# Optimization experiments

Measured on AMD Instinct MI355X. Metric: run time of the kernel, lower is better.

## Reference

```python
import math
import jax
import jax.numpy as jnp
from jax import lax

D_MODEL = 2048
BATCH = 4
SEQ = 4096
DEPTH = 4

GRID_W = 64
CTX_LEN = 256
N_MIXERS = 3
N_HYENA = (DEPTH + 2) // 3
N_HGRN = (DEPTH + 1) // 3
N_GLA = DEPTH // 3
N_MOD = 6
FFN_HIDDEN = 256 * (-(-8 * D_MODEL // (3 * 256)))
RMS_EPS = 1e-6
CHUNK = 64

HYENA_ORDER = 2
FILTER_BANDS = 16
FILTER_EMB = 1 + 2 * FILTER_BANDS
FILTER_HIDDEN = 64
HYENA_DECAY_TARGET = 1e-2
HYENA_SHORT_DECAY_PCT = 0.3
HYENA_LONG_DECAY_PCT = 1.5
HYENA_DECAY_MIN = math.log(HYENA_DECAY_TARGET) / HYENA_LONG_DECAY_PCT
HYENA_DECAY_MAX = math.log(HYENA_DECAY_TARGET) / HYENA_SHORT_DECAY_PCT

HGRN_EXPAND = 128
HGRN_HEADS = D_MODEL // HGRN_EXPAND
HGRN_IN_DIM = 5 * D_MODEL

GLA_HEADS = 4
GLA_KEY_DIM = D_MODEL // 2
GLA_VAL_DIM = D_MODEL
GLA_DK = GLA_KEY_DIM // GLA_HEADS
GLA_GATE_RANK = 16
GLA_GATE_NORM = 16.0
GLA_IN_DIM = 2 * GLA_KEY_DIM + 2 * GLA_VAL_DIM + 2 * GLA_GATE_RANK


def rms_norm(x, g):
    xf = x.astype(jnp.float32)
    y = xf * lax.rsqrt(jnp.mean(xf * xf, axis=-1, keepdims=True) + RMS_EPS)
    return (y * g.astype(jnp.float32)).astype(x.dtype)


def head_rms_norm(o, g, n_heads):
    b, l, d = o.shape
    y = rms_norm(o.reshape(b, l, n_heads, d // n_heads), g.reshape(n_heads, d // n_heads))
    return y.reshape(b, l, d)


def modulate(h, shift, scale):
    return h * (1.0 + scale) + shift


def to_heads(a, n_heads):
    b, l, d = a.shape
    return a.reshape(b, l, n_heads, d // n_heads).transpose(0, 2, 1, 3)


def from_heads(a):
    b, h, l, d = a.shape
    return a.transpose(0, 2, 1, 3).reshape(b, l, h * d)


def swiglu(h, w_in, w_out):
    gate, up = jnp.split(h @ w_in, 2, axis=-1)
    return (jax.nn.silu(gate) * up) @ w_out


def short_conv3(u, w, n_rows):
    b, l, ch = u.shape
    r = u.reshape(b, n_rows, l // n_rows, ch)
    p = jnp.pad(r, ((0, 0), (0, 0), (1, 1), (0, 0)))
    y = w[0] * p[:, :, :-2] + w[1] * r + w[2] * p[:, :, 2:]
    return y.reshape(b, l, ch)


def hyena_filters(seq_len, fw1, fb1, ffreq, fw2, fb2, fwout):
    f32 = jnp.float32
    d = fwout.shape[-1] // (2 * HYENA_ORDER)
    pos = jnp.arange(seq_len, dtype=f32)
    t = pos / max(seq_len - 1, 1)
    bands = jnp.arange(1, FILTER_BANDS + 1, dtype=f32)
    ang = (2.0 * math.pi / seq_len) * pos[:, None] * bands[None, :]
    z = jnp.concatenate([t[:, None], jnp.cos(ang), -jnp.sin(ang)], axis=-1)
    hid = jnp.sin(ffreq[0].astype(f32) * (z @ fw1.astype(f32) + fb1.astype(f32)))
    hid = jnp.sin(ffreq[1].astype(f32) * (hid @ fw2.astype(f32) + fb2.astype(f32)))
    h = (hid @ fwout.astype(f32)).reshape(seq_len, 2, HYENA_ORDER, d)
    deltas = jnp.abs(jnp.linspace(HYENA_DECAY_MIN, HYENA_DECAY_MAX, d, dtype=f32))
    h = h * jnp.exp(-t[:, None] * deltas[None, :])[:, None, None, :]
    full = jnp.concatenate(
        [h[:, 0], jnp.zeros((1, HYENA_ORDER, d), f32), h[: seq_len - 1, 1][::-1]], axis=0)
    full = full / jnp.sum(jnp.abs(full), axis=0, keepdims=True)
    return jnp.fft.rfft(full, axis=0)


def fft_long_conv(u, h_freq, skip):
    l = u.shape[1]
    uf = u.astype(jnp.float32)
    y = jnp.fft.irfft(jnp.fft.rfft(uf, n=2 * l, axis=1) * h_freq[None], n=2 * l, axis=1)[:, :l]
    return (y + uf * skip.astype(jnp.float32)).astype(u.dtype)


def hyena_mix(h, n_rows, w_in, conv_w, fw1, fb1, ffreq, fw2, fb2, fwout, fskip, w_out):
    l = h.shape[1]
    v, x1, x2 = jnp.split(short_conv3(h @ w_in, conv_w, n_rows), 3, axis=-1)
    h_freq = hyena_filters(l, fw1, fb1, ffreq, fw2, fb2, fwout)
    z = x1 * fft_long_conv(v, h_freq[:, 0], fskip[0])
    z = x2 * fft_long_conv(z, h_freq[:, 1], fskip[1])
    return z @ w_out


def chunk_gla(q, k, v, g, s0):
    out_dtype = v.dtype
    q, k, v, g = (a.astype(jnp.float32) for a in (q, k, v, g))
    b, nh, l, _ = q.shape
    dv = v.shape[-1]
    n = l // CHUNK

    def to_chunks(a):
        return jnp.moveaxis(a.reshape(b, nh, n, CHUNK, a.shape[-1]), 2, 0)

    mask = jnp.tril(jnp.ones((CHUNK, CHUNK), bool))[:, :, None]

    def step(s, inp):
        qi, ki, vi, gi = inp
        bcum = jnp.cumsum(gi, axis=2)
        diff = bcum[:, :, :, None, :] - bcum[:, :, None, :, :]
        decay = jnp.exp(jnp.where(mask, diff, -jnp.inf))
        att = jnp.einsum('bhtd,bhsd,bhtsd->bhts', qi, ki, decay)
        o = (jnp.einsum('bhts,bhsv->bhtv', att, vi)
             + jnp.einsum('bhtd,bhdv->bhtv', qi * jnp.exp(bcum), s))
        btot = bcum[:, :, -1:, :]
        s_new = (jnp.exp(btot[:, :, 0, :])[..., None] * s
                 + jnp.einsum('bhsd,bhsv->bhdv', ki * jnp.exp(btot - bcum), vi))
        return s_new, o

    s_fin, oc = lax.scan(step, s0, tuple(to_chunks(a) for a in (q, k, v, g)))
    o = jnp.moveaxis(oc, 0, 2).reshape(b, nh, l, dv)
    return o.astype(out_dtype), s_fin


def prefix_scan(ctx_in, lat_in, reverse):
    if reverse:
        ctx_in = tuple(jnp.flip(a, axis=2) for a in ctx_in)
        lat_in = tuple(jnp.flip(a, axis=2) for a in lat_in)
    b, nh, _, dk = ctx_in[0].shape
    s0 = jnp.zeros((b, nh, dk, ctx_in[2].shape[-1]), jnp.float32)
    o_ctx, s_ctx = chunk_gla(*ctx_in, s0)
    o_lat, _ = chunk_gla(*lat_in, s_ctx)
    if reverse:
        o_ctx, o_lat = jnp.flip(o_ctx, axis=2), jnp.flip(o_lat, axis=2)
    return o_ctx, o_lat


def bidir_recurrence(ctx_dirs, lat_dirs):
    oc_f, ol_f = prefix_scan(ctx_dirs[0], lat_dirs[0], False)
    oc_b, ol_b = prefix_scan(ctx_dirs[1], lat_dirs[1], True)
    return from_heads(oc_f + oc_b), from_heads(ol_f + ol_b)


def hgrn2_inputs(h, w_in, lb):
    q, i_in, gate, f_fwd, f_bwd = jnp.split(h @ w_in, 5, axis=-1)
    q = to_heads(jax.nn.silu(q), HGRN_HEADS)
    v = to_heads(i_in, HGRN_HEADS)
    dirs = []
    for f_raw, lb_d in ((f_fwd, lb[0]), (f_bwd, lb[1])):
        log_f = jnp.logaddexp(jnp.log(lb_d),
                              jnp.log1p(-lb_d) + jax.nn.log_sigmoid(f_raw.astype(jnp.float32)))
        dirs.append((q, to_heads(-jnp.expm1(log_f), HGRN_HEADS), v, to_heads(log_f, HGRN_HEADS)))
    return dirs, gate


def hgrn2_mix(h_ctx, h_lat, layer_idx, w_in, lb_logits, onorm_g, w_out):
    lb_cum = jnp.cumsum(jax.nn.softmax(lb_logits.astype(jnp.float32), axis=1), axis=1)
    lb = lb_cum[:, layer_idx] - lb_cum[:, 0]
    ctx_dirs, g_ctx = hgrn2_inputs(h_ctx, w_in, lb)
    lat_dirs, g_lat = hgrn2_inputs(h_lat, w_in, lb)
    o_ctx, o_lat = bidir_recurrence(ctx_dirs, lat_dirs)
    y_ctx = (head_rms_norm(o_ctx, onorm_g, HGRN_HEADS) * jax.nn.silu(g_ctx)) @ w_out
    y_lat = (head_rms_norm(o_lat, onorm_g, HGRN_HEADS) * jax.nn.silu(g_lat)) @ w_out
    return y_ctx, y_lat


def gla_inputs(h, w_in, w_up, b_up):
    k0 = GLA_KEY_DIM
    v0 = 2 * GLA_KEY_DIM
    g0 = v0 + GLA_VAL_DIM
    a0 = g0 + GLA_VAL_DIM
    q, k, v, gate, a_f, a_b = jnp.split(h @ w_in, [k0, v0, g0, a0, a0 + GLA_GATE_RANK], axis=-1)
    q = to_heads(q * GLA_DK ** -0.5, GLA_HEADS)
    k = to_heads(k, GLA_HEADS)
    v = to_heads(v, GLA_HEADS)
    dirs = []
    for dr, a in enumerate((a_f, a_b)):
        log_a = jax.nn.log_sigmoid((a @ w_up[dr] + b_up[dr]).astype(jnp.float32)) / GLA_GATE_NORM
        dirs.append((q, k, v, to_heads(log_a, GLA_HEADS)))
    return dirs, gate


def gla_mix(h_ctx, h_lat, w_in, w_up, b_up, onorm_g, w_out):
    ctx_dirs, g_ctx = gla_inputs(h_ctx, w_in, w_up, b_up)
    lat_dirs, g_lat = gla_inputs(h_lat, w_in, w_up, b_up)
    o_ctx, o_lat = bidir_recurrence(ctx_dirs, lat_dirs)
    y_ctx = (head_rms_norm(o_ctx, onorm_g, GLA_HEADS) * jax.nn.silu(g_ctx)) @ w_out
    y_lat = (head_rms_norm(o_lat, onorm_g, GLA_HEADS) * jax.nn.silu(g_lat)) @ w_out
    return y_ctx, y_lat


def setup_inputs(seed: int = 0) -> dict:
    key = jax.random.key(seed)
    keys = iter(jax.random.split(key, 40))

    def nrm(shape, scale):
        return jax.random.normal(next(keys), shape, jnp.float32) * scale

    d = D_MODEL
    return {
        'x': nrm((BATCH, SEQ, d), 1.0),
        'c': nrm((BATCH, d), 1.0),
        'ctx': nrm((BATCH, CTX_LEN, d), 1.0),
        'c_ctx': nrm((d,), 1.0),
        'w_mod': nrm((DEPTH, d, N_MOD * d), 0.5 * d ** -0.5),
        'b_mod': nrm((DEPTH, N_MOD * d), 0.01),
        'norm1_g': 1.0 + nrm((DEPTH, d), 0.01),
        'norm2_g': 1.0 + nrm((DEPTH, d), 0.01),
        'w_ffn_in': nrm((DEPTH, d, 2 * FFN_HIDDEN), d ** -0.5),
        'w_ffn_out': nrm((DEPTH, FFN_HIDDEN, d), FFN_HIDDEN ** -0.5),
        'final_g': 1.0 + nrm((d,), 0.01),
        'hy_w_in': nrm((N_HYENA, d, 3 * d), d ** -0.5),
        'hy_conv_w': nrm((N_HYENA, 3, 3 * d), 3 ** -0.5),
        'hy_fw1': nrm((N_HYENA, FILTER_EMB, FILTER_HIDDEN), FILTER_EMB ** -0.5),
        'hy_fb1': nrm((N_HYENA, FILTER_HIDDEN), 0.1),
        'hy_ffreq': 1.0 + nrm((N_HYENA, 2, FILTER_HIDDEN), 0.1),
        'hy_fw2': nrm((N_HYENA, FILTER_HIDDEN, FILTER_HIDDEN), FILTER_HIDDEN ** -0.5),
        'hy_fb2': nrm((N_HYENA, FILTER_HIDDEN), 0.1),
        'hy_fwout': nrm((N_HYENA, FILTER_HIDDEN, 2 * HYENA_ORDER * d), FILTER_HIDDEN ** -0.5),
        'hy_fskip': nrm((N_HYENA, HYENA_ORDER, d), 0.1),
        'hy_w_out': nrm((N_HYENA, d, d), d ** -0.5),
        'hg_w_in': nrm((N_HGRN, d, HGRN_IN_DIM), d ** -0.5),
        'hg_lb_logits': nrm((2, DEPTH, d), 0.1),
        'hg_onorm_g': 1.0 + nrm((N_HGRN, d), 0.01),
        'hg_w_out': nrm((N_HGRN, d, d), d ** -0.5),
        'gla_w_in': nrm((N_GLA, d, GLA_IN_DIM), d ** -0.5),
        'gla_w_up': nrm((N_GLA, 2, GLA_GATE_RANK, GLA_KEY_DIM), GLA_GATE_RANK ** -0.5),
        'gla_b_up': nrm((N_GLA, 2, GLA_KEY_DIM), 0.1),
        'gla_onorm_g': 1.0 + nrm((N_GLA, GLA_VAL_DIM), 0.01),
        'gla_w_out': nrm((N_GLA, GLA_VAL_DIM, d), GLA_VAL_DIM ** -0.5),
    }


def reference(x, c, ctx, c_ctx, w_mod, b_mod, norm1_g, norm2_g, w_ffn_in, w_ffn_out, final_g,
              hy_w_in, hy_conv_w, hy_fw1, hy_fb1, hy_ffreq, hy_fw2, hy_fb2, hy_fwout, hy_fskip,
              hy_w_out, hg_w_in, hg_lb_logits, hg_onorm_g, hg_w_out,
              gla_w_in, gla_w_up, gla_b_up, gla_onorm_g, gla_w_out):
    rows = x.shape[1] // GRID_W
# ... rest of the reference not shown
```

## Files before the change

### kernel.hip

```cpp
#ifdef HOST_EMU
#include "emu.h"
#else
#include <hip/hip_runtime.h>
#include <cstdio>
#endif

#ifndef MK_PER_PHASE
#define MK_PER_PHASE 0
#endif

#ifndef DBG_ONLY
#define DBG_ONLY (-1)
#endif
#ifndef DBG_MASK
#define DBG_MASK 0
#endif
#define DBG(n) (DBG_ONLY < 0 || DBG_ONLY == (n) || ((DBG_MASK >> (n)) & 1))
#ifndef PROBE_MASK
#define PROBE_MASK 0
#endif
#define REPS(b) (((PROBE_MASK >> (b)) & 1) ? 2 : 1)
#define DI __device__ __forceinline__
typedef unsigned short bf16_t;
typedef short bf16x8 __attribute__((ext_vector_type(8)));
// ... 481 lines not shown
    const float* in[30]; float* out; unsigned char* ws;
    DI const float* x() const { return in[0]; }
    DI bf16_t* X() const { return (bf16_t*)(ws + WS_X); }
    DI bf16_t* HN() const { return (bf16_t*)(ws + WS_HN); }
    DI bf16_t* U() const { return (bf16_t*)(ws + WS_U); }
    DI float* O2() const { return (float*)(ws + WS_O2); }
    DI bf16_t* O4() const { return (bf16_t*)(ws + WS_O2); }
    DI bf16_t* Z2T() const { return (bf16_t*)(ws + WS_O2); }
    DI float* GA() const { return (float*)(ws + WS_GA); }
    DI float* MODV(int l) const { return (float*)(ws + WS_MODV) + (size_t)l * 5 * NMOD * D; }
    DI float* LB() const { return (float*)(ws + WS_LB); }
    DI float* HID2L(int j) const { return (float*)(ws + WS_HID2L) + (size_t)j * SEQ * 64; }
    DI float* HID2C(int j) const { return (float*)(ws + WS_HID2C) + (size_t)j * CL * 64; }
};

DI void transpose_weight(const float* src, bf16_t* dst, int K, int Nsrc, int Ndst, int mode, float* tile  ) {
    const int tid = tidx(), nkt = K / 64, nnt = Ndst / 256, ntiles = nkt * nnt;
    const int kk = tid >> 6, n4 = tid & 63;
    f32x4 r[8];
#define TW_LOAD(tix_) do { const int kt_ = (tix_) % nkt, nt_ = (tix_) / nkt; int sc_ = nt_ * 256 + 4 * n4; \
        if (mode == 1) sc_ = (4 * n4 < 128) ? 128 * nt_ + 4 * n4 : FF + 128 * nt_ + (4 * n4 - 128); \
        _Pragma("unroll") for (int i = 0; i < 8; ++i) r[i] = (sc_ < Nsrc) ? *(const f32x4*)(src + (size_t)(kt_ * 64 + kk + 8 * i) * Nsrc + sc_) : (f32x4){0.f, 0.f, 0.f, 0.f}; } while (0)
    int tix = blockIdx.x;
    if (tix < ntiles) TW_LOAD(tix);
    for (; tix < ntiles; tix += gridDim.x) {
        const int k0 = (tix % nkt) * 64, n0 = (tix / nkt) * 256;
        __syncthreads();
#pragma unroll
        for (int i = 0; i < 8; ++i) *(f32x4*)(tile + (kk + 8 * i) * 260 + 4 * n4) = r[i];
        __syncthreads();
        if (tix + (int)gridDim.x < ntiles) TW_LOAD(tix + (int)gridDim.x);
        {   const int nn = tid >> 1, kh = (tid & 1) * 32; bf16_t* dp = dst + (size_t)(n0 + nn) * K + k0 + kh;
#pragma unroll
            for (int q = 0; q < 4; ++q) { float v[8];
#pragma unroll
                for (int i = 0; i < 8; ++i) v[i] = tile[(kh + 8 * q + i) * 260 + nn];
                u32x4 w; w.x = pack_bf2(v[0], v[1]); w.y = pack_bf2(v[2], v[3]); w.z = pack_bf2(v[4], v[5]); w.w = pack_bf2(v[6], v[7]);
                *(u32x4*)(dp + 8 * q) = w; } }
    }
#undef TW_LOAD
    __syncthreads();
}

DI void modv_items(const Ctx& c, float* lds_f) {
    float* sc = lds_f;
    float* part = lds_f + 5 * D;
    const int tid = tidx(), lane = tid & 63, kq = tid >> 6;
    const int nitems = DEPTH * (NMOD * D / 256);
    bool have_sc = false;
    for (int it = (int)gridDim.x - 1 - (int)blockIdx.x; it < nitems; it += gridDim.x) {
        if (!have_sc) { for (int i = tid; i < 5 * D; i += NTHREADS) { const int r = i / D, k = i % D; const float v = r < 4 ? c.in[1][r * D + k] : c.in[3][k]; sc[i] = silu_f(v); } have_sc = true; }
        __syncthreads();
        const int l = it / (NMOD * D / 256), cb = it % (NMOD * D / 256);
        const float* wp = c.in[4] + (size_t)l * D * (NMOD * D) + cb * 256 + 4 * lane;
        float a[5][4];
#pragma unroll
        for (int r = 0; r < 5; ++r)
#pragma unroll
            for (int j = 0; j < 4; ++j) a[r][j] = 0.f;
#pragma unroll 8
        for (int k = kq; k < D; k += 8) { const float4 w = *(const float4*)(wp + (size_t)k * (NMOD * D));
#pragma unroll
            for (int r = 0; r < 5; ++r) { const float s = sc[r * D + k]; a[r][0] += s * w.x; a[r][1] += s * w.y; a[r][2] += s * w.z; a[r][3] += s * w.w; } }
#pragma unroll
        for (int r = 0; r < 5; ++r)
#pragma unroll
            for (int j = 0; j < 4; ++j) part[(kq * 5 + r) * 256 + 4 * lane + j] = a[r][j];
        __syncthreads();
        for (int o = tid; o < 5 * 256; o += NTHREADS) { const int r = o / 256, n = o % 256; float s = c.in[5][(size_t)l * NMOD * D + cb * 256 + n];
#pragma unroll
            for (int q = 0; q < 8; ++q) s += part[(q * 5 + r) * 256 + n];
            c.MODV(l)[(size_t)r * NMOD * D + cb * 256 + n] = s; }
        __syncthreads();
    }
}

DI void hid2_items(const Ctx& c, float* lds_f) {
    float* zb = lds_f;
    float* h1 = lds_f + 8 * 36;
    const int tid = tidx(), p = tid >> 6, j = tid & 63;
    const int per_layer = (SEQ + CL) / 8, nitems = 2 * per_layer;
    for (int it = blockIdx.x; it < nitems; it += gridDim.x) {
        const int jl = it / per_layer, r = it % per_layer;
        const bool isl = r < SEQ / 8; const int L = isl ? SEQ : CL; const int pos = (isl ? r : r - SEQ / 8) * 8 + p;
        if (j < 33) { float z;
            if (j == 0) z = (float)pos / (float)(L - 1);
            else { const int band = (j <= 16) ? j : j - 16; const int ph = (pos * band) & (L - 1); const float rev = (float)ph / (float)L;
// ... 2 lines not shown
        __syncthreads();
        {   const float* fw1 = c.in[13] + (size_t)jl * 33 * 64; float s = c.in[14][jl * 64 + j];
            for (int i = 0; i < 33; ++i) s += zb[p * 36 + i] * fw1[i * 64 + j];
            h1[p * 64 + j] = sinf(c.in[15][(jl * 2 + 0) * 64 + j] * s); }
        __syncthreads();
        {   const float* fw2 = c.in[16] + (size_t)jl * 64 * 64; float s = c.in[17][jl * 64 + j];
            for (int i = 0; i < 64; ++i) s += h1[p * 64 + i] * fw2[i * 64 + j];
            const float o = sinf(c.in[15][(jl * 2 + 1) * 64 + j] * s);
            (isl ? c.HID2L(jl) : c.HID2C(jl))[(size_t)pos * 64 + j] = o; }
        __syncthreads();
    }
}

DI void prologue_phase(const Ctx& c, unsigned char* lds) {
    float* lf = (float*)lds;
    for (int j = 0; j < 2; ++j) {
        transpose_weight(c.in[11] + (size_t)j * D * HY_N, (bf16_t*)(c.ws + WS_WHYIN) + (size_t)j * HY_N * D, D, HY_N, HY_N, 0, lf);
        transpose_weight(c.in[20] + (size_t)j * D * D, (bf16_t*)(c.ws + WS_WHYOUT) + (size_t)j * D * D, D, D, D, 0, lf);
    }
    transpose_weight(c.in[21], (bf16_t*)(c.ws + WS_WHGIN), D, HG_N, HG_N, 0, lf);
    transpose_weight(c.in[24], (bf16_t*)(c.ws + WS_WHGOUT), D, D, D, 0, lf);
    transpose_weight(c.in[25], (bf16_t*)(c.ws + WS_WGLIN), D, GLA_N, GLA_NP, 0, lf);
    transpose_weight(c.in[29], (bf16_t*)(c.ws + WS_WGLOUT), D, D, D, 0, lf);
    for (int l = 0; l < DEPTH; ++l) {
        transpose_weight(c.in[8] + (size_t)l * D * 2 * FF, (bf16_t*)(c.ws + WS_WFIN) + (size_t)l * 2 * FF * D, D, 2 * FF, 2 * FF, 1, lf);
        transpose_weight(c.in[9] + (size_t)l * FF * D, (bf16_t*)(c.ws + WS_WFOUT) + (size_t)l * D * FF, FF, D, D, 0, lf);
    }
    modv_items(c, lf);
    __syncthreads();
    hid2_items(c, lf);
    for (int i = blockIdx.x * NTHREADS + tidx(); i < 2 * D; i += gridDim.x * NTHREADS) {
        const int dir = i / D, d = i % D; const float* lg = c.in[22] + (size_t)dir * DEPTH * D + d;
        const float l0 = lg[0], l1 = lg[D], l2 = lg[2 * D], l3 = lg[3 * D]; const float mx = fmaxf(fmaxf(l0, l1), fmaxf(l2, l3));
        const float e0 = expf(l0 - mx), e1 = expf(l1 - mx), e2 = expf(l2 - mx), e3 = expf(l3 - mx);
        c.LB()[i] = e1 / (e0 + e1 + e2 + e3);
    }
}

template <bool F32> struct XRawT { typedef float4 type; };
template <> struct XRawT<false> { typedef u32x2 type; };
DI float4 cvt4(const float4& r) { return r; }
DI float4 cvt4(const u32x2& r) { return make_float4(u_as_f(r.x << 16), u_as_f(r.x & 0xffff0000u), u_as_f(r.y << 16), u_as_f(r.y & 0xffff0000u)); }
// ... 12 lines not shown
        for (int q = 0; q < NI; ++q) { float4 s = make_float4(0.f, 0.f, 0.f, 0.f);
#pragma unroll
            for (int k = 0; k < NP; ++k) { s.x += p[q][k].x; s.y += p[q][k].y; s.z += p[q][k].z; s.w += p[q][k].w; }
            const int i = ib + q; v[i].x += gt[i].x * s.x; v[i].y += gt[i].y * s.y; v[i].z += gt[i].z * s.z; v[i].w += gt[i].w * s.w; } }
}
template <bool LF32, bool CF32>
DI void norm_mod_phase(const void* Xl, const void* Xc, bf16_t* Xcw, const float* g, const float* modv_l, int shift_i, int scale_i, bf16_t* HNp, int nrows, const float* P, int nparts, const float* pgate) {
    typedef typename XRawT<LF32>::type raw_t;
    const int tid_ = tidx(); const int lane = tid_ & 63, wv = tid_ >> 6;
    const int gw = blockIdx.x * 8 + wv, nw = gridDim.x * 8;
    const int nlat = nrows < T ? nrows : T;
    if constexpr (!LF32) {
    const bf16_t* Xb = (const bf16_t*)Xl;
    for (int base = gw * 8; base < nlat; base += nw * 8) {
        const float* mv = modv_l + (size_t)(base / SEQ) * NMOD * D;
        u32x4 nx[4], ny[4];
#pragma unroll
        for (int i = 0; i < 4; ++i) { nx[i] = *(const u32x4*)(Xb + (size_t)base * D + i * 512 + lane * 8); ny[i] = *(const u32x4*)(Xb + (size_t)(base + 1) * D + i * 512 + lane * 8); }
        float4 ca[8], cb[8];
        {   f32x4 ra[12], rb[12];
#pragma unroll
            for (int i = 0; i < 8; ++i) { const int e = (i >> 1) * 512 + lane * 8 + (i & 1) * 4; const f32x4 gq = *(const f32x4*)(g + e), sq = *(const f32x4*)(mv + scale_i * D + e), hq = *(const f32x4*)(mv + shift_i * D + e);
                ra[i] = gq; if (i < 4) ra[8 + i] = sq; else rb[i - 4] = sq; rb[4 + i] = hq; }
            PIN12(ra); PIN12(rb);
#pragma unroll
            for (int i = 0; i < 8; ++i) { const f32x4 gq = ra[i], sq = i < 4 ? ra[8 + i] : rb[i - 4], hq = rb[4 + i];
                ca[i] = make_float4(gq[0] * (1.0f + sq[0]), gq[1] * (1.0f + sq[1]), gq[2] * (1.0f + sq[2]), gq[3] * (1.0f + sq[3])); cb[i] = make_float4(hq[0], hq[1], hq[2], hq[3]); } }
#pragma unroll 2
        for (int r = 0; r < 8; ++r) { const int row = base + r; float4 v[8]; float ss = 0.f;
#pragma unroll
            for (int i = 0; i < 4; ++i) { const u32x4 x = nx[i]; nx[i] = ny[i];
                v[2 * i] = make_float4(u_as_f(x.x << 16), u_as_f(x.x & 0xffff0000u), u_as_f(x.y << 16), u_as_f(x.y & 0xffff0000u));
                v[2 * i + 1] = make_float4(u_as_f(x.z << 16), u_as_f(x.z & 0xffff0000u), u_as_f(x.w << 16), u_as_f(x.w & 0xffff0000u)); }
            if (r < 6) {
#pragma unroll
                for (int i = 0; i < 4; ++i) ny[i] = *(const u32x4*)(Xb + (size_t)(row + 2) * D + i * 512 + lane * 8); }
#pragma unroll
            for (int i = 0; i < 8; ++i) ss += v[i].x * v[i].x + v[i].y * v[i].y + v[i].z * v[i].z + v[i].w * v[i].w;
            ss = wave_sum(ss);
            const float rstd = rsqrtf(ss * (1.0f / D) + RMS_EPS);
#pragma unroll
            for (int i = 0; i < 4; ++i) { const int a = 2 * i, b = 2 * i + 1; u32x4 w;
                w.x = pack_bf2(v[a].x * rstd * ca[a].x + cb[a].x, v[a].y * rstd * ca[a].y + cb[a].y); w.y = pack_bf2(v[a].z * rstd * ca[a].z + cb[a].z, v[a].w * rstd * ca[a].w + cb[a].w);
                w.z = pack_bf2(v[b].x * rstd * ca[b].x + cb[b].x, v[b].y * rstd * ca[b].y + cb[b].y); w.w = pack_bf2(v[b].z * rstd * ca[b].z + cb[b].z, v[b].w * rstd * ca[b].w + cb[b].w);
                *(u32x4*)(HNp + (size_t)row * D + i * 512 + lane * 8) = w; } }
    }
    } else {
    for (int base = gw * 8; base < nlat; base += nw * 8) {
        const float* mv = modv_l + (size_t)(base / SEQ) * NMOD * D;
        float4 ca[8], cb[8];
#pragma unroll
// ... 259 lines not shown
    for (int cblk = blockIdx.x; cblk < 256; cblk += gridDim.x) {
        const int chain = (gridDim.x == 256) ? ((cblk & 7) * 32 + (cblk >> 3)) : cblk;
        const int sl = chain % NSL, dir = (chain / NSL) & 1, h = (chain / (2 * NSL)) % NH, b = chain / (2 * NSL * NH);
        f32x4 Sacc[NDTW][4];
#pragma unroll
        for (int i = 0; i < NDTW; ++i)
#pragma unroll
            for (int v = 0; v < 4; ++v) Sacc[i][v] = (f32x4){0.f, 0.f, 0.f, 0.f};
        u32x4 rqA[NCH], rkA[NCH], rvA, rqB[NCH], rkB[NCH], rvB; f32x4 reA = (f32x4){0.f, 0.f, 0.f, 0.f}, reB = reA;
#define SEQ_CIDX(n) (((n) < 4) ? (dir ? 3 - (n) : (n)) : 4 + (dir ? 63 - ((n) - 4) : ((n) - 4)))
#define SEQ_ROW0(ci) (((ci) < 4) ? (T + b * CL + 64 * (ci)) : (b * SEQ + 64 * ((ci) - 4)))
#define SEQ_LOAD(S_, n) do { const int ci_ = SEQ_CIDX(n), r0_ = SEQ_ROW0(ci_); const size_t bhc_ = (size_t)(b * NH + h) * 68 + ci_; \
            _Pragma("unroll") for (int i = 0; i < NCH; ++i) { const int cx = tid + NTHREADS * i; \
                rq##S_[i] = *(const u32x4*)(QTg + ((size_t)dir * TT + r0_ + cx / (DK / 8)) * (NH * DK) + h * DK + 8 * (cx % (DK / 8))); \
                rk##S_[i] = *(const u32x4*)(KTg + ((size_t)dir * NBHC + bhc_) * (DK * 64) + (size_t)cx * 8); } \
            rv##S_ = *(const u32x4*)(VTg + bhc_ * (DV * 64) + (size_t)(sl * 64) * 64 + (size_t)tid * 8); \
            if (tid < DK / 2) re##S_ = *(const f32x4*)(EMg + ((size_t)dir * NBHC + bhc_) * (2 * DK) + 4 * tid); } while (0)
#define SEQ_STAGE(S_) do { \
            _Pragma("unroll") for (int i = 0; i < NCH; ++i) { const int cx = tid + NTHREADS * i; \
                *(u32x4*)(qt + (cx / (DK / 8)) * QS + 8 * (cx % (DK / 8))) = rq##S_[i]; *(u32x4*)(ktT + (cx >> 3) * TS + 8 * (cx & 7)) = rk##S_[i]; } \
            *(u32x4*)(vTs + (tid >> 3) * TS + 8 * (tid & 7)) = rv##S_; \
            if (tid < DK / 2) *(f32x4*)(em + 4 * tid) = re##S_; } while (0)
#define SEQ_STEP(n_) do { \
            const int r0 = SEQ_ROW0(SEQ_CIDX(n_)); const int tt = w & 3, vt0 = 2 * (w >> 2); \
            bf16_t* op = c.O4() + (size_t)(dir * 2 + 1) * TT * D + (size_t)(r0 + 16 * tt + fr) * D + h * DV + sl * 64 + 4 * fq; \
            _Pragma("unroll") for (int i = 0; i < NDTW; ++i) { const int dd = 16 * (w * NDTW + i) + fr; const float e1 = em[dd]; \
                _Pragma("unroll") for (int v = 0; v < 4; ++v) { Sacc[i][v] *= e1; \
                    _Pragma("unroll") for (int jj = 0; jj < 4; ++jj) ST[(16 * v + 4 * fq + jj) * QS + dd] = f2bf(Sacc[i][v][jj]); } } \
            lds_barrier(); \
            {   f32x4 o0 = (f32x4){0.f, 0.f, 0.f, 0.f}, o1 = o0; \
                _Pragma("unroll") for (int k0 = 0; k0 < DK; k0 += 32) { const bf16x8 y = *(const bf16x8*)(qt + (16 * tt + fr) * QS + k0 + 8 * fq); \
// ... 138 lines not shown
    lds_barrier();
    { cpx* p = buf + PADI((tid >> 5) * 512 + (tid & 31)); fft_load16<34>(v, p); fft_fwd_pass_store<34>(v, p, (float)(tid & 31) * (1.0f / 512.0f)); }
    lds_barrier();
    fft_load16<2>(v, buf + PADI((tid >> 1) * 32 + (tid & 1)));
    dft16_dif(v);
    const float sgn = (tid & 1) ? -1.0f : 1.0f; const float th = pin_f((float)(tid & 1) * (1.0f / 32.0f));
    const cpx w1 = {cos_rev(th), -sin_rev(th)}; cpx wp = w1;
#pragma unroll
    for (int k1 = 0; k1 < 16; ++k1) { cpx y = v[brev4(k1)]; if (k1 > 0) { y = cmul(y, wp); if (k1 < 15) wp = cmul(wp, w1); }
        const cpx o = cpx_swap(y); H[k1] = {o.re + sgn * y.re, o.im + sgn * y.im}; }
    lds_barrier();
}
DI void fft2_conv(cpx (&v0)[16], cpx (&v1)[16], cpx* A0, cpx* A1, const cpx (&H)[16]) {
    const int tid = tidx();
    {   const int o = PADI(tid); fft2_fwd_pass_store<544>(v0, v1, A0 + o, A1 + o, (float)tid * (1.0f / 8192.0f)); }
    __syncthreads();
    {   const int o = PADI((tid >> 5) * 512 + (tid & 31)); fft_load16<34>(v0, A0 + o); fft_load16<34>(v1, A1 + o); fft2_fwd_pass_store<34>(v0, v1, A0 + o, A1 + o, (float)(tid & 31) * (1.0f / 512.0f)); }
    __syncthreads();
    {   const int o = PADI((tid >> 1) * 32 + (tid & 1)); fft_load16<2>(v0, A0 + o); fft_load16<2>(v1, A1 + o);
        dft16_dif(v0); dft16_dif(v1);
        const float sgn = (tid & 1) ? -1.0f : 1.0f; const float th = pin_f((float)(tid & 1) * (1.0f / 32.0f));
        const cpx w1 = {cos_rev(th), -sin_rev(th)}; cpx wp = w1;
#pragma unroll
        for (int k1 = 0; k1 < 16; ++k1) { cpx y0 = v0[brev4(k1)], y1 = v1[brev4(k1)];
            if (k1 > 0) { y0 = cmul(y0, wp); y1 = cmul(y1, wp); }
            const cpx o0 = cpx_swap(y0), o1 = cpx_swap(y1);
            const cpx R0 = cmul((cpx){o0.re + sgn * y0.re, o0.im + sgn * y0.im}, H[k1]), R1 = cmul((cpx){o1.re + sgn * y1.re, o1.im + sgn * y1.im}, H[k1]);
            const cpx q0 = cpx_swap(R0), q1 = cpx_swap(R1);
            cpx z0 = {q0.re + sgn * R0.re, q0.im + sgn * R0.im}, z1 = {q1.re + sgn * R1.re, q1.im + sgn * R1.im};
            if (k1 > 0) { z0 = cmulc(z0, wp); z1 = cmulc(z1, wp); if (k1 < 15) wp = cmul(wp, w1); }
            PIN4(z0.re, z0.im, z1.re, z1.im);
            v0[brev4(k1)] = z0; v1[brev4(k1)] = z1; }
        dft16_dit_inv(v0); dft16_dit_inv(v1);
        fft_store16<2>(v0, A0 + o); fft_store16<2>(v1, A1 + o); }
    __syncthreads();
    {   const int o = PADI((tid >> 5) * 512 + (tid & 31)); fft2_inv_pass_load<34>(v0, v1, A0 + o, A1 + o, (float)(tid & 31) * (1.0f / 512.0f)); fft_store16<34>(v0, A0 + o); fft_store16<34>(v1, A1 + o); }
    __syncthreads();
    {   const int o = PADI(tid); fft2_inv_pass_load<544>(v0, v1, A0 + o, A1 + o, (float)tid * (1.0f / 8192.0f)); }
    __syncthreads();
}
DI float conv3_at(const bf16_t* row, int pos, int W, float w0, float w1, float w2) {
    const int cc = pos & (W - 1);
    const float u0 = cc > 0 ? bf2f(row[pos - 1]) : 0.f, u1 = bf2f(row[pos]), u2 = cc < W - 1 ? bf2f(row[pos + 1]) : 0.f;
    return w0 * u0 + w1 * u1 + w2 * u2;
}
DI float conv3_wave(const bf16_t* row, int pos, float w0, float w1, float w2) {
    const float u1 = bf2f(row[pos]);
    return w0 * lane_prev(u1) + w1 * u1 + w2 * lane_next(u1);
}
DI float block_sum_lds(float v, float* red  ) {
    v = wave_sum(v);
    lds_barrier();
    { const int t_ = tidx(); if ((t_ & 63) == 0) red[t_ >> 6] = v; }
    lds_barrier();
// ... 258 lines not shown
        if (IN(base + 1)) _Pragma("unroll 1") for (int rep_ = 0; rep_ < REPS(2); ++rep_) {
            if (DBG(2) && kind == 0) {
                pg8::Gemm g{(const bf16_t*)(c.ws + WS_WHYIN) + (size_t)j * HY_N * D, c.HN(), HY_N, rows, D, D}; pg8::StaticOrder S; S.init(HY_N, rows, G, bid);
                EpiStoreBf16 E{c.U(), TT};
                pg8::gemm_phase<EpiStoreBf16, pg8::StaticOrder>(glds, g, S, E);
            } else if (DBG(3) && kind == 1) {
                pg8::Gemm g{c.HN(), (const bf16_t*)(c.ws + WS_WHGIN), rows, HG_N, D, D}; pg8::StaticOrder S; S.init(rows, HG_N, G, bid);
                EpiHgIn E{c.U(), c.LB()};
                pg8::gemm_phase<EpiHgIn, pg8::StaticOrder>(glds, g, S, E);
            } else if (DBG(4) && kind == 2) {
                pg8::Gemm g{c.HN(), (const bf16_t*)(c.ws + WS_WGLIN), rows, GLA_NP, D, D}; pg8::StaticOrder S; S.init(rows, GLA_NP, G, bid);
                EpiGlaIn E{c.U(), c.GA()};
                pg8::gemm_phase<EpiGlaIn, pg8::StaticOrder>(glds, g, S, E);
            }
        }
        SEAM(base + 1);
        if (IN(base + 2)) {
            if (DBG(5) && kind == 0) _Pragma("unroll 1") for (int rep_ = 0; rep_ < REPS(3); ++rep_) hyena_conv_phase(c, j, need_ctx, lds);
            else if (DBG(6) && kind == 1) _Pragma("unroll 1") for (int rep_ = 0; rep_ < REPS(4); ++rep_) scan_prep_phase<128, 128, 16, false>(c, lds);
            else if (DBG(7) && kind == 2) _Pragma("unroll 1") for (int rep_ = 0; rep_ < REPS(4); ++rep_) scan_prep_phase<256, 512, 4, true>(c, lds);
        }
        SEAM(base + 2);
        if (IN(base + 3)) {
            if (DBG(13) && kind == 1) scan_seq_phase<128, 128, 16>(c, lds);
            else if (DBG(14) && kind == 2) scan_seq_phase<256, 512, 4>(c, lds);
        }
        if (kind != 0) SEAM(base + 3);
        if (IN(base + 4)) _Pragma("unroll 1") for (int rep_ = 0; rep_ < REPS(1); ++rep_) {
            if (DBG(8) && kind == 0) transpose_z_phase(c.Z2T(), c.HN(), rows, lds);
            else if (DBG(8) && kind == 1) headnorm_phase<128>(c.O4(), c.in[23] + (size_t)j * D, c.U(), HG_N, 4096, c.HN(), rows);
// ... 11 lines not shown
                pg8::Gemm g{c.HN() + (size_t)T * D, wt, TC, D, D / 8, D}; pg8::SplitKOrder S; S.init(TC, D, 8, G, bid);
                EpiPartial E{P1};
                pg8::gemm_phase<EpiPartial, pg8::SplitKOrder>(glds, g, S, E); }
        }
        SEAM(base + 5);
        const int frows = ctx_ffn ? TT : T;
        if (DBG(1) && IN(base + 6)) {
            if (l == 0) norm_mod_phase<false, true>(c.X(), c.in[2], c.X() + (size_t)T * D, c.in[7] + (size_t)l * D, modv, 3, 4, c.HN(), frows, P1, ctx_ffn ? 8 : 0, modv + (size_t)NBATCH * NMOD * D + 2 * D);
            else norm_mod_phase<false, false>(c.X(), c.X() + (size_t)T * D, c.X() + (size_t)T * D, c.in[7] + (size_t)l * D, modv, 3, 4, c.HN(), frows, P1, ctx_ffn ? 8 : 0, modv + (size_t)NBATCH * NMOD * D + 2 * D); }
        SEAM(base + 6);
        if (DBG(10) && IN(base + 7)) _Pragma("unroll 1") for (int rep_ = 0; rep_ < REPS(6); ++rep_) {
            pg8::Gemm g{c.HN(), (const bf16_t*)(c.ws + WS_WFIN) + (size_t)l * 2 * FF * D, frows, 2 * FF, D, D}; pg8::StaticOrder S; S.init(frows, 2 * FF, G, bid);
            EpiSwiGLU E{c.U()};
            pg8::gemm_phase<EpiSwiGLU, pg8::StaticOrder>(glds, g, S, E);
        }
        SEAM(base + 7);
        if (DBG(11) && IN(base + 8)) {
            const bf16_t* wt = (const bf16_t*)(c.ws + WS_WFOUT) + (size_t)l * D * FF;
            {   pg8::Gemm g{c.U(), wt, T, D, FF, FF}; pg8::StaticOrder S; S.init(T, D, G, bid);
                EpiResid<false> E{c.X(), c.X(), modv + 5 * D};
                pg8::gemm_phase<EpiResid<false>, pg8::StaticOrder>(glds, g, S, E); }
            if (ctx_ffn) {
                pg8::Gemm g{c.U() + (size_t)T * FF, wt, TC, D, FF / 4, FF}; pg8::SplitKOrder S; S.init(TC, D, 4, G, bid);
                EpiPartial E{P2};
                pg8::gemm_phase<EpiPartial, pg8::SplitKOrder>(glds, g, S, E); }
        }
        SEAM(base + 8);
    }
    if (DBG(12) && IN(N_PHASES - 1)) final_norm_phase(c.X(), c.in[10], c.out, T);
#undef IN
#undef SEAM
}

extern "C" void kernel_launch(void* const* d_in, const int* in_sizes, int n_in, void* d_out, int out_size, void* d_ws, size_t ws_size, hipStream_t stream) {
    static int grid = 0;
    if (grid == 0) {
        if (n_in != 30 || out_size != T * D || ws_size < WS_END) { fprintf(stderr, "kernel_launch: unexpected shapes (n_in %d out %d ws %zu need %zu)\n", n_in, out_size, ws_size, (size_t)WS_END); grid = -1; return; }
        int dev = 0, cus = 0, per_cu = 0;
        if (hipGetDevice(&dev) != hipSuccess || hipDeviceGetAttribute(&cus, hipDeviceAttributeMultiprocessorCount, dev) != hipSuccess) { grid = -1; return; }
        if (hipFuncSetAttribute((const void*)fwd_kernel, hipFuncAttributeMaxDynamicSharedMemorySize, LDS_BYTES) != hipSuccess) { fprintf(stderr, "kernel_launch: hipFuncSetAttribute failed\n"); grid = -1; return; }
        if (hipOccupancyMaxActiveBlocksPerMultiprocessor(&per_cu, (const void*)fwd_kernel, NTHREADS, LDS_BYTES) != hipSuccess || per_cu < 1) fprintf(stderr, "kernel_launch: occupancy query reports %d\n", per_cu);
// ... 18 lines not shown
```

Measured before the change: 9.147 ms.

## Defer weight conversion into idle blocks of later phases and tweak several kernels

The prologue's fp32-to-bf16 weight transposes for layers after the first are split into tile ranges. With a 256-block grid, those ranges run on blocks left idle by tail-quantised GEMM phases in earlier layers, instead of all being done up front. transpose_weight gains double-buffered tiles. The diff also narrows the modv column chunk to 192, deepens the norm prefetch from two rows to four, and swaps full __syncthreads for lds_barrier in the FFT convolution. The schedule relies on fragile constexpr slot arithmetic and a 256-block grid, and the converted weights must be complete before each layer reads them.

```diff
diff --git a/kernel.hip b/kernel.hip
--- a/kernel.hip
+++ b/kernel.hip
@@ -519,63 +519,105 @@
     DI float* HID2C(int j) const { return (float*)(ws + WS_HID2C) + (size_t)j * CL * 64; }
 };
 
-DI void transpose_weight(const float* src, bf16_t* dst, int K, int Nsrc, int Ndst, int mode, float* tile  ) {
-    const int tid = tidx(), nkt = K / 64, nnt = Ndst / 256, ntiles = nkt * nnt;
+DI void transpose_weight(const float* src, bf16_t* dst, int K, int Nsrc, int Ndst, int mode, float* tile  , int t0, int t1, int wid, int nw) {
+    const int tid = tidx(), nkt = K / 64, ntiles = t1;
     const int kk = tid >> 6, n4 = tid & 63;
-    f32x4 r[8];
-#define TW_LOAD(tix_) do { const int kt_ = (tix_) % nkt, nt_ = (tix_) / nkt; int sc_ = nt_ * 256 + 4 * n4; \
+    f32x4 r[2][8];
+#define TW_LOAD(s_, tix_) do { if ((tix_) < ntiles) { const int kt_ = (tix_) % nkt, nt_ = (tix_) / nkt; int sc_ = nt_ * 256 + 4 * n4; \
         if (mode == 1) sc_ = (4 * n4 < 128) ? 128 * nt_ + 4 * n4 : FF + 128 * nt_ + (4 * n4 - 128); \
-        _Pragma("unroll") for (int i = 0; i < 8; ++i) r[i] = (sc_ < Nsrc) ? *(const f32x4*)(src + (size_t)(kt_ * 64 + kk + 8 * i) * Nsrc + sc_) : (f32x4){0.f, 0.f, 0.f, 0.f}; } while (0)
-    int tix = blockIdx.x;
-    if (tix < ntiles) TW_LOAD(tix);
-    for (; tix < ntiles; tix += gridDim.x) {
-        const int k0 = (tix % nkt) * 64, n0 = (tix / nkt) * 256;
+        _Pragma("unroll") for (int i = 0; i < 8; ++i) r[s_][i] = (sc_ < Nsrc) ? *(const f32x4*)(src + (size_t)(kt_ * 64 + kk + 8 * i) * Nsrc + sc_) : (f32x4){0.f, 0.f, 0.f, 0.f}; } } while (0)
+#define TW_OUT(s_, tix_) do { if ((tix_) < ntiles) { const int k0 = ((tix_) % nkt) * 64, n0 = ((tix_) / nkt) * 256; const float* tl_ = tile + (s_) * (64 * 260); \
+        const int nn = tid >> 1, kh = (tid & 1) * 32; bf16_t* dp = dst + (size_t)(n0 + nn) * K + k0 + kh; \
+        _Pragma("unroll") for (int q = 0; q < 4; ++q) { float v[8]; \
+            _Pragma("unroll") for (int i = 0; i < 8; ++i) v[i] = tl_[(kh + 8 * q + i) * 260 + nn]; \
+            u32x4 w; w.x = pack_bf2(v[0], v[1]); w.y = pack_bf2(v[2], v[3]); w.z = pack_bf2(v[4], v[5]); w.w = pack_bf2(v[6], v[7]); \
+            *(u32x4*)(dp + 8 * q) = w; } } } while (0)
+    int tix = t0 + wid;
+    TW_LOAD(0, tix); TW_LOAD(1, tix + nw);
+    for (; tix < ntiles; tix += 2 * nw) {
         __syncthreads();
 #pragma unroll
-        for (int i = 0; i < 8; ++i) *(f32x4*)(tile + (kk + 8 * i) * 260 + 4 * n4) = r[i];
+        for (int i = 0; i < 8; ++i) *(f32x4*)(tile + (kk + 8 * i) * 260 + 4 * n4) = r[0][i];
+        if (tix + nw < ntiles) {
+#pragma unroll
+            for (int i = 0; i < 8; ++i) *(f32x4*)(tile + 64 * 260 + (kk + 8 * i) * 260 + 4 * n4) = r[1][i]; }
         __syncthreads();
-        if (tix + (int)gridDim.x < ntiles) TW_LOAD(tix + (int)gridDim.x);
-        {   const int nn = tid >> 1, kh = (tid & 1) * 32; bf16_t* dp = dst + (size_t)(n0 + nn) * K + k0 + kh;
-#pragma unroll
-            for (int q = 0; q < 4; ++q) { float v[8];
-#pragma unroll
-                for (int i = 0; i < 8; ++i) v[i] = tile[(kh + 8 * q + i) * 260 + nn];
-                u32x4 w; w.x = pack_bf2(v[0], v[1]); w.y = pack_bf2(v[2], v[3]); w.z = pack_bf2(v[4], v[5]); w.w = pack_bf2(v[6], v[7]);
-                *(u32x4*)(dp + 8 * q) = w; } }
+        TW_LOAD(0, tix + 2 * nw); TW_LOAD(1, tix + 3 * nw);
+        TW_OUT(0, tix); TW_OUT(1, tix + nw);
     }
 #undef TW_LOAD
+#undef TW_OUT
     __syncthreads();
+}
+
+constexpr int TPB = 14;
+__host__ __device__ constexpr int inproj_n(int l) { return l % 3 == 0 ? HY_N : (l % 3 == 1 ? HG_N : GLA_NP); }
+__host__ __device__ constexpr int idle_a(int l) { return l >= DEPTH - 1 ? 0 : (256 - ((TT / 256) * (inproj_n(l) / 256)) % 256) % 256; }
+__host__ __device__ constexpr int idle_b(int l) { return l >= 2 ? 0 : (256 - ((TT / 256) * (2 * FF / 256)) % 256) % 256; }
+__host__ __device__ constexpr int layer_tiles(int L) { return (D / 64) * (inproj_n(L) / 256) + (D / 64) * (D / 256) + (D / 64) * (2 * FF / 256) + (FF / 64) * (D / 256); }
+__host__ __device__ constexpr int slot_a_end(int L) { return L == 0 ? 0 : (idle_a(L - 1) * (L == 1 ? 12 : TPB) < layer_tiles(L) ? idle_a(L - 1) * (L == 1 ? 12 : TPB) : layer_tiles(L)); }
+__host__ __device__ constexpr int slot_b_end(int L) { return L == 0 ? 0 : (slot_a_end(L) + idle_b(L - 1) * TPB < layer_tiles(L) ? slot_a_end(L) + idle_b(L - 1) * TPB : layer_tiles(L)); }
+constexpr int TPB_C = 11;
+__host__ __device__ constexpr int slot_c_end(int L) { return (L == 0 || L > 2) ? slot_b_end(L) : (slot_b_end(L) + 128 * TPB_C < layer_tiles(L) ? slot_b_end(L) + 128 * TPB_C : layer_tiles(L)); }
+__host__ __device__ constexpr int extra_c(int l) { return 128 * TPB_C - (slot_c_end(l + 1) - slot_b_end(l + 1)); }
+__host__ __device__ constexpr int imin_c(int a, int b) { return a < b ? a : b; }
+constexpr int L3_C0 = slot_a_end(3), L3_C1 = imin_c(L3_C0 + extra_c(0), layer_tiles(3)), L3_C2 = imin_c(L3_C1 + extra_c(1), layer_tiles(3));
+static_assert(DEPTH == 4, "background slot arithmetic assumes four layers");
+DI void convert_layer(const Ctx& c, int L, int t0, int t1, int wid, int nw, float* lf) {
+    const int kind = L % 3, j = L / 3;
+    int base = 0;
+#pragma unroll 1
+    for (int m = 0; m < 4; ++m) {
+        const float* src; bf16_t* dst; int K = D, nsrc = D, ndst = D, mode = 0;
+        if (m == 0) {
+            if (kind == 0) { src = c.in[11] + (size_t)j * D * HY_N; dst = (bf16_t*)(c.ws + WS_WHYIN) + (size_t)j * HY_N * D; nsrc = HY_N; ndst = HY_N; }
+            else if (kind == 1) { src = c.in[21]; dst = (bf16_t*)(c.ws + WS_WHGIN); nsrc = HG_N; ndst = HG_N; }
+            else { src = c.in[25]; dst = (bf16_t*)(c.ws + WS_WGLIN); nsrc = GLA_N; ndst = GLA_NP; }
+        } else if (m == 1) {
+            if (kind == 0) { src = c.in[20] + (size_t)j * D * D; dst = (bf16_t*)(c.ws + WS_WHYOUT) + (size_t)j * D * D; }
+            else if (kind == 1) { src = c.in[24]; dst = (bf16_t*)(c.ws + WS_WHGOUT); }
+            else { src = c.in[29]; dst = (bf16_t*)(c.ws + WS_WGLOUT); }
+        } else if (m == 2) { src = c.in[8] + (size_t)L * D * 2 * FF; dst = (bf16_t*)(c.ws + WS_WFIN) + (size_t)L * 2 * FF * D; nsrc = 2 * FF; ndst = 2 * FF; mode = 1; }
+        else { src = c.in[9] + (size_t)L * FF * D; dst = (bf16_t*)(c.ws + WS_WFOUT) + (size_t)L * D * FF; K = FF; }
+        const int nt = (K / 64) * (ndst / 256);
+        const int lo = t0 - base > 0 ? t0 - base : 0, hi = t1 - base < nt ? t1 - base : nt;
+        if (lo < hi) transpose_weight(src, dst, K, nsrc, ndst, mode, lf, lo, hi, wid, nw);
+        base += nt;
+    }
 }
 
 DI void modv_items(const Ctx& c, float* lds_f) {
     float* sc = lds_f;
     float* part = lds_f + 5 * D;
     const int tid = tidx(), lane = tid & 63, kq = tid >> 6;
-    const int nitems = DEPTH * (NMOD * D / 256);
+    constexpr int CW = 192, CPL = NMOD * D / CW;
+    const int nitems = DEPTH * CPL;
     bool have_sc = false;
     for (int it = (int)gridDim.x - 1 - (int)blockIdx.x; it < nitems; it += gridDim.x) {
         if (!have_sc) { for (int i = tid; i < 5 * D; i += NTHREADS) { const int r = i / D, k = i % D; const float v = r < 4 ? c.in[1][r * D + k] : c.in[3][k]; sc[i] = silu_f(v); } have_sc = true; }
         __syncthreads();
-        const int l = it / (NMOD * D / 256), cb = it % (NMOD * D / 256);
-        const float* wp = c.in[4] + (size_t)l * D * (NMOD * D) + cb * 256 + 4 * lane;
+        const int l = it / CPL, cb = it % CPL;
+        const float* wp = c.in[4] + (size_t)l * D * (NMOD * D) + cb * CW + 4 * lane;
         float a[5][4];
 #pragma unroll
         for (int r = 0; r < 5; ++r)
 #pragma unroll
             for (int j = 0; j < 4; ++j) a[r][j] = 0.f;
+        if (lane < CW / 4) {
 #pragma unroll 8
-        for (int k = kq; k < D; k += 8) { const float4 w = *(const float4*)(wp + (size_t)k * (NMOD * D));
-#pragma unroll
-            for (int r = 0; r < 5; ++r) { const float s = sc[r * D + k]; a[r][0] += s * w.x; a[r][1] += s * w.y; a[r][2] += s * w.z; a[r][3] += s * w.w; } }
+            for (int k = kq; k < D; k += 8) { const float4 w = *(const float4*)(wp + (size_t)k * (NMOD * D));
+#pragma unroll
+                for (int r = 0; r < 5; ++r) { const float s = sc[r * D + k]; a[r][0] += s * w.x; a[r][1] += s * w.y; a[r][2] += s * w.z; a[r][3] += s * w.w; } } }
 #pragma unroll
         for (int r = 0; r < 5; ++r)
 #pragma unroll
             for (int j = 0; j < 4; ++j) part[(kq * 5 + r) * 256 + 4 * lane + j] = a[r][j];
         __syncthreads();
-        for (int o = tid; o < 5 * 256; o += NTHREADS) { const int r = o / 256, n = o % 256; float s = c.in[5][(size_t)l * NMOD * D + cb * 256 + n];
-#pragma unroll
-            for (int q = 0; q < 8; ++q) s += part[(q * 5 + r) * 256 + n];
-            c.MODV(l)[(size_t)r * NMOD * D + cb * 256 + n] = s; }
+        for (int o = tid; o < 5 * 256; o += NTHREADS) { const int r = o / 256, n = o % 256;
+            if (n < CW) { float s = c.in[5][(size_t)l * NMOD * D + cb * CW + n];
+#pragma unroll
+                for (int q = 0; q < 8; ++q) s += part[(q * 5 + r) * 256 + n];
+                c.MODV(l)[(size_t)r * NMOD * D + cb * CW + n] = s; } }
         __syncthreads();
     }
 }
@@ -608,18 +650,9 @@
 
 DI void prologue_phase(const Ctx& c, unsigned char* lds) {
     float* lf = (float*)lds;
-    for (int j = 0; j < 2; ++j) {
-        transpose_weight(c.in[11] + (size_t)j * D * HY_N, (bf16_t*)(c.ws + WS_WHYIN) + (size_t)j * HY_N * D, D, HY_N, HY_N, 0, lf);
-        transpose_weight(c.in[20] + (size_t)j * D * D, (bf16_t*)(c.ws + WS_WHYOUT) + (size_t)j * D * D, D, D, D, 0, lf);
-    }
-    transpose_weight(c.in[21], (bf16_t*)(c.ws + WS_WHGIN), D, HG_N, HG_N, 0, lf);
-    transpose_weight(c.in[24], (bf16_t*)(c.ws + WS_WHGOUT), D, D, D, 0, lf);
-    transpose_weight(c.in[25], (bf16_t*)(c.ws + WS_WGLIN), D, GLA_N, GLA_NP, 0, lf);
-    transpose_weight(c.in[29], (bf16_t*)(c.ws + WS_WGLOUT), D, D, D, 0, lf);
-    for (int l = 0; l < DEPTH; ++l) {
-        transpose_weight(c.in[8] + (size_t)l * D * 2 * FF, (bf16_t*)(c.ws + WS_WFIN) + (size_t)l * 2 * FF * D, D, 2 * FF, 2 * FF, 1, lf);
-        transpose_weight(c.in[9] + (size_t)l * FF * D, (bf16_t*)(c.ws + WS_WFOUT) + (size_t)l * D * FF, FF, D, D, 0, lf);
-    }
+    {   const bool bg = gridDim.x == 256;
+#pragma unroll 1
+        for (int L = 0; L < DEPTH; ++L) convert_layer(c, L, bg ? (L == 3 ? L3_C2 : slot_c_end(L)) : 0, layer_tiles(L), blockIdx.x, gridDim.x, lf); }
     modv_items(c, lf);
     __syncthreads();
     hid2_items(c, lf);
@@ -662,9 +695,10 @@
     const bf16_t* Xb = (const bf16_t*)Xl;
     for (int base = gw * 8; base < nlat; base += nw * 8) {
         const float* mv = modv_l + (size_t)(base / SEQ) * NMOD * D;
-        u32x4 nx[4], ny[4];
-#pragma unroll
-        for (int i = 0; i < 4; ++i) { nx[i] = *(const u32x4*)(Xb + (size_t)base * D + i * 512 + lane * 8); ny[i] = *(const u32x4*)(Xb + (size_t)(base + 1) * D + i * 512 + lane * 8); }
+        u32x4 nx[4], ny[4], nz[4], nw4[4];
+#pragma unroll
+        for (int i = 0; i < 4; ++i) { nx[i] = *(const u32x4*)(Xb + (size_t)base * D + i * 512 + lane * 8); ny[i] = *(const u32x4*)(Xb + (size_t)(base + 1) * D + i * 512 + lane * 8);
+            nz[i] = *(const u32x4*)(Xb + (size_t)(base + 2) * D + i * 512 + lane * 8); nw4[i] = *(const u32x4*)(Xb + (size_t)(base + 3) * D + i * 512 + lane * 8); }
         float4 ca[8], cb[8];
         {   f32x4 ra[12], rb[12];
 #pragma unroll
@@ -677,12 +711,12 @@
 #pragma unroll 2
         for (int r = 0; r < 8; ++r) { const int row = base + r; float4 v[8]; float ss = 0.f;
 #pragma unroll
-            for (int i = 0; i < 4; ++i) { const u32x4 x = nx[i]; nx[i] = ny[i];
+            for (int i = 0; i < 4; ++i) { const u32x4 x = nx[i]; nx[i] = ny[i]; ny[i] = nz[i]; nz[i] = nw4[i];
                 v[2 * i] = make_float4(u_as_f(x.x << 16), u_as_f(x.x & 0xffff0000u), u_as_f(x.y << 16), u_as_f(x.y & 0xffff0000u));
                 v[2 * i + 1] = make_float4(u_as_f(x.z << 16), u_as_f(x.z & 0xffff0000u), u_as_f(x.w << 16), u_as_f(x.w & 0xffff0000u)); }
-            if (r < 6) {
-#pragma unroll
-                for (int i = 0; i < 4; ++i) ny[i] = *(const u32x4*)(Xb + (size_t)(row + 2) * D + i * 512 + lane * 8); }
+            if (r < 4) {
+#pragma unroll
+                for (int i = 0; i < 4; ++i) nw4[i] = *(const u32x4*)(Xb + (size_t)(row + 4) * D + i * 512 + lane * 8); }
 #pragma unroll
             for (int i = 0; i < 8; ++i) ss += v[i].x * v[i].x + v[i].y * v[i].y + v[i].z * v[i].z + v[i].w * v[i].w;
             ss = wave_sum(ss);
@@ -972,7 +1006,7 @@
             _Pragma("unroll") for (int i = 0; i < NCH; ++i) { const int cx = tid + NTHREADS * i; \
                 rq##S_[i] = *(const u32x4*)(QTg + ((size_t)dir * TT + r0_ + cx / (DK / 8)) * (NH * DK) + h * DK + 8 * (cx % (DK / 8))); \
                 rk##S_[i] = *(const u32x4*)(KTg + ((size_t)dir * NBHC + bhc_) * (DK * 64) + (size_t)cx * 8); } \
-            rv##S_ = *(const u32x4*)(VTg + bhc_ * (DV * 64) + (size_t)(sl * 64) * 64 + (size_t)tid * 8); \
+            rv##S_ = *(const u32x4*)(VTg + bhc_ * (DV * 64) + (size_t)(sl * 64) * 64 + (size_t)tidx() * 8);        \
             if (tid < DK / 2) re##S_ = *(const f32x4*)(EMg + ((size_t)dir * NBHC + bhc_) * (2 * DK) + 4 * tid); } while (0)
 #define SEQ_STAGE(S_) do { \
             _Pragma("unroll") for (int i = 0; i < NCH; ++i) { const int cx = tid + NTHREADS * i; \
@@ -1141,9 +1175,9 @@
 DI void fft2_conv(cpx (&v0)[16], cpx (&v1)[16], cpx* A0, cpx* A1, const cpx (&H)[16]) {
     const int tid = tidx();
     {   const int o = PADI(tid); fft2_fwd_pass_store<544>(v0, v1, A0 + o, A1 + o, (float)tid * (1.0f / 8192.0f)); }
-    __syncthreads();
+    lds_barrier();
     {   const int o = PADI((tid >> 5) * 512 + (tid & 31)); fft_load16<34>(v0, A0 + o); fft_load16<34>(v1, A1 + o); fft2_fwd_pass_store<34>(v0, v1, A0 + o, A1 + o, (float)(tid & 31) * (1.0f / 512.0f)); }
-    __syncthreads();
+    lds_barrier();
     {   const int o = PADI((tid >> 1) * 32 + (tid & 1)); fft_load16<2>(v0, A0 + o); fft_load16<2>(v1, A1 + o);
         dft16_dif(v0); dft16_dif(v1);
         const float sgn = (tid & 1) ? -1.0f : 1.0f; const float th = pin_f((float)(tid & 1) * (1.0f / 32.0f));
@@ -1160,11 +1194,11 @@
             v0[brev4(k1)] = z0; v1[brev4(k1)] = z1; }
         dft16_dit_inv(v0); dft16_dit_inv(v1);
         fft_store16<2>(v0, A0 + o); fft_store16<2>(v1, A1 + o); }
-    __syncthreads();
+    lds_barrier();
     {   const int o = PADI((tid >> 5) * 512 + (tid & 31)); fft2_inv_pass_load<34>(v0, v1, A0 + o, A1 + o, (float)(tid & 31) * (1.0f / 512.0f)); fft_store16<34>(v0, A0 + o); fft_store16<34>(v1, A1 + o); }
-    __syncthreads();
+    lds_barrier();
     {   const int o = PADI(tid); fft2_inv_pass_load<544>(v0, v1, A0 + o, A1 + o, (float)tid * (1.0f / 8192.0f)); }
-    __syncthreads();
+    lds_barrier();
 }
 DI float conv3_at(const bf16_t* row, int pos, int W, float w0, float w1, float w2) {
     const int cc = pos & (W - 1);
@@ -1453,6 +1487,7 @@
                 pg8::gemm_phase<EpiGlaIn, pg8::StaticOrder>(glds, g, S, E);
             }
         }
+        if (IN(base + 1) && G == 256 && l + 1 < DEPTH && idle_a(l) > 0 && bid >= 256 - idle_a(l)) convert_layer(c, l + 1, 0, slot_a_end(l + 1), bid - (256 - idle_a(l)), idle_a(l), (float*)lds);
         SEAM(base + 1);
         if (IN(base + 2)) {
             if (DBG(5) && kind == 0) _Pragma("unroll 1") for (int rep_ = 0; rep_ < REPS(3); ++rep_) hyena_conv_phase(c, j, need_ctx, lds);
@@ -1494,6 +1529,7 @@
             EpiSwiGLU E{c.U()};
             pg8::gemm_phase<EpiSwiGLU, pg8::StaticOrder>(glds, g, S, E);
         }
+        if (IN(base + 7) && G == 256 && l + 1 < DEPTH && idle_b(l) > 0 && bid >= 256 - idle_b(l)) convert_layer(c, l + 1, slot_a_end(l + 1), slot_b_end(l + 1), bid - (256 - idle_b(l)), idle_b(l), (float*)lds);
         SEAM(base + 7);
         if (DBG(11) && IN(base + 8)) {
             const bf16_t* wt = (const bf16_t*)(c.ws + WS_WFOUT) + (size_t)l * D * FF;
@@ -1505,6 +1541,9 @@
                 EpiPartial E{P2};
                 pg8::gemm_phase<EpiPartial, pg8::SplitKOrder>(glds, g, S, E); }
         }
+        if (IN(base + 8) && G == 256 && ctx_ffn && l + 1 < DEPTH && bid >= 128) {
+#pragma unroll 1
+            for (int q = 0; q < 2; ++q) convert_layer(c, q ? 3 : l + 1, q ? (l == 0 ? L3_C0 : L3_C1) : slot_b_end(l + 1), q ? (l == 0 ? L3_C1 : L3_C2) : slot_c_end(l + 1), bid - 128, 128, (float*)lds); }
         SEAM(base + 8);
     }
     if (DBG(12) && IN(N_PHASES - 1)) final_norm_phase(c.X(), c.in[10], c.out, T);
```

Measured after the change: 9.081 ms. About the same (-0.7%).
